# Optimization experiments

Measured on AMD Instinct MI355X. Metric: run time of the kernel, lower is better.

## Reference

```python
"""One layer of a hybrid decoder trunk with sandwich RMSNorm.

Token-mixing sub-layer: parallel branches with learned gates (Griffin/Hawk style merge).
  h = RMSNorm_pre(x); one combined input projection h @ w_in whose columns are split into
  [RWKV-7 r,k,v + decay / in-context-rate / gate low-rank downs | S5 input u | two per-channel gates].
  Branch A: RWKV-7 time mixing (data-dependent decay, vector-valued delta-rule state).
  Branch B: S5 diagonal complex SSM over channel groups of 16, 64 complex states per group,
            ZOH discretisation, associative scan, Re(C s) + D u, then GELU + sigmoid GLU.
  Each branch -> D_MODEL via its own projection, merged as sigmoid(gA)*A + sigmoid(gB)*B,
  then one output projection; post-RMSNorm output added to the residual.
Channel sub-layer: gated MLP with a causal depthwise conv (width 3) between up-projection and
  activation; sandwich RMSNorm.
Input x: (BATCH, SEQ, D_MODEL) float32; output: (BATCH, SEQ, D_MODEL).
"""
import math
import jax, jax.numpy as jnp
from jax import lax

D_MODEL = 1024
BATCH = 8
SEQ = 4096
DEPTH = 1

RWKV_WIDTH = D_MODEL // 2
RWKV_HEAD = 64
RWKV_HEADS = RWKV_WIDTH // RWKV_HEAD
DECAY_RANK = 64
AAA_RANK = 64
GATE_RANK = 128
RWKV_SPLITS = (RWKV_WIDTH, 2 * RWKV_WIDTH, 3 * RWKV_WIDTH,
               3 * RWKV_WIDTH + DECAY_RANK, 3 * RWKV_WIDTH + DECAY_RANK + AAA_RANK)
N_RWKV_COLS = 3 * RWKV_WIDTH + DECAY_RANK + AAA_RANK + GATE_RANK
LNX_EPS = 64e-5
S5_WIDTH = D_MODEL // 2
S5_GROUP = 16
S5_GROUPS = S5_WIDTH // S5_GROUP
S5_STATE = 64
STEP_MIN = 1e-3
STEP_MAX = 1e-1
N_IN_COLS = N_RWKV_COLS + S5_WIDTH + 2 * D_MODEL
D_FF = 256 * ((8 * D_MODEL // 3 + 255) // 256)
CONV_WIDTH = 3
NORM_EPS = 1e-6


def rms_norm(x, g):
    xf = x.astype(jnp.float32)
    y = xf * lax.rsqrt(jnp.mean(xf * xf, axis=-1, keepdims=True) + NORM_EPS)
    return y.astype(x.dtype) * g


def token_shift(p, mu):
    prev = jnp.pad(p, ((0, 0), (1, 0), (0, 0)))[:, :-1]
    return p + (prev - p) * mu


def wkv7_scan(r, decay, k, v, a_vec, b_vec):
    bsz, _, nh, n = r.shape

    def step(S, inp):
        r_t, w_t, k_t, v_t, a_t, b_t = inp
        sa = jnp.einsum('bhij,bhj->bhi', S, a_t)
        S = (S * w_t[:, :, None, :] + sa[..., None] * b_t[:, :, None, :]
             + v_t[..., None] * k_t[:, :, None, :])
        return S, jnp.einsum('bhij,bhj->bhi', S, r_t)

    xs = tuple(jnp.moveaxis(t, 1, 0) for t in (r, decay, k, v, a_vec, b_vec))
    S0 = jnp.zeros((bsz, nh, n, n), jnp.float32)
    _, ys = lax.scan(step, S0, xs)
    return jnp.moveaxis(ys, 0, 1)


def rwkv7_branch(p, mu, w0, w2, a0, a2, g2, k_k, k_a, r_k, lnx_w, lnx_b):
    dtype = p.dtype
    f32 = jnp.float32
    bsz, L, _ = p.shape
    p = token_shift(p.astype(f32), mu.astype(f32))
    r, k, v, wd, ad, gd = jnp.split(p, RWKV_SPLITS, axis=-1)
    w = -jax.nn.softplus(-(w0 + jnp.tanh(wd) @ w2)) - 0.5
    decay = jnp.exp(-jnp.exp(w))
    a = jax.nn.sigmoid(a0 + ad @ a2)
    g = jax.nn.sigmoid(gd) @ g2
    hs = (bsz, L, RWKV_HEADS, RWKV_HEAD)
    kk = (k * k_k).reshape(hs)
    kk = kk / jnp.maximum(jnp.linalg.norm(kk, axis=-1, keepdims=True), 1e-12)
    k = k * (1.0 + (a - 1.0) * k_a)
    rh, kh, vh = r.reshape(hs), k.reshape(hs), v.reshape(hs)
    ah = a.reshape(hs)
    y = wkv7_scan(rh, decay.reshape(hs), kh, vh, -kk, kk * ah)
    mean = jnp.mean(y, axis=-1, keepdims=True)
    var = jnp.mean(jnp.square(y - mean), axis=-1, keepdims=True)
    y = ((y - mean) * lax.rsqrt(var + LNX_EPS)).reshape(bsz, L, RWKV_WIDTH) * lnx_w + lnx_b
    bonus = jnp.sum(rh * kh * r_k, axis=-1, keepdims=True) * vh
    y = (y + bonus.reshape(bsz, L, RWKV_WIDTH)) * g
    return y.astype(dtype)


def s5_combine(left, right):
    a_i, b_i = left
    a_j, b_j = right
    return a_j * a_i, a_j * b_i + b_j


def s5_branch(u, a_re, a_im, b_re, b_im, c_re, c_im, d, log_step, w_glu, b_glu):
    f32 = jnp.float32
    bsz, L, _ = u.shape
    lam = lax.complex(a_re.astype(f32), a_im.astype(f32))
    dt = jnp.exp(log_step.astype(f32))[:, None]
    a_bar = jnp.exp(lam * dt)
    b_bar = ((a_bar - 1.0) / lam)[..., None] * lax.complex(b_re.astype(f32), b_im.astype(f32))
    c = lax.complex(c_re.astype(f32), c_im.astype(f32))
    ug = u.astype(f32).reshape(bsz, L, S5_GROUPS, S5_GROUP)
    bu = jnp.einsum('gpc,blgc->blgp', b_bar, ug.astype(jnp.complex64))
    a_elems = jnp.broadcast_to(a_bar, (1, L, S5_GROUPS, S5_STATE))
    _, states = lax.associative_scan(s5_combine, (a_elems, bu), axis=1)
    y = jnp.real(jnp.einsum('gcp,blgp->blgc', c, states)) + d.astype(f32).reshape(S5_GROUPS, S5_GROUP) * ug
    y = jax.nn.gelu(y.reshape(bsz, L, S5_WIDTH)).astype(u.dtype)
    return y * jax.nn.sigmoid(y @ w_glu + b_glu)


def conv_ffn(h, w_up, conv_w, conv_b, w_down):
    L = h.shape[1]
    z = h @ w_up
    zp = jnp.pad(z, ((0, 0), (CONV_WIDTH - 1, 0), (0, 0)))
    z = conv_b + sum(conv_w[j] * zp[:, j:j + L] for j in range(CONV_WIDTH))
    gate, val = jnp.split(z, 2, axis=-1)
    return (jax.nn.gelu(gate) * val) @ w_down


def setup_inputs(seed: int = 0) -> dict:
    key = jax.random.key(seed)
    ks = jax.random.split(key, 40)
    f32 = jnp.float32
    Ld, W, G, P, C, F = DEPTH, RWKV_WIDTH, S5_GROUPS, S5_STATE, S5_GROUP, D_FF

    def nrm(k, shape, scale):
        return jax.random.normal(k, shape, f32) * scale

    def gain(k, shape):
        return 1.0 + 0.05 * jax.random.normal(k, shape, f32)

    n = jnp.arange(P, dtype=f32)
    return {
        'x': nrm(ks[0], (BATCH, SEQ, D_MODEL), 1.0),
        'norm_mix_pre': gain(ks[1], (Ld, D_MODEL)),
        'norm_mix_post': gain(ks[2], (Ld, D_MODEL)),
        'norm_ffn_pre': gain(ks[3], (Ld, D_MODEL)),
        'norm_ffn_post': gain(ks[4], (Ld, D_MODEL)),
        'w_in': nrm(ks[5], (Ld, D_MODEL, N_IN_COLS), D_MODEL ** -0.5),
        'b_gate': nrm(ks[6], (Ld, 2 * D_MODEL), 0.02),
        'rwkv_shift_mu': jax.random.uniform(ks[7], (Ld, N_RWKV_COLS), f32, 0.0, 1.0),
        'rwkv_w0': jax.random.uniform(ks[8], (Ld, W), f32, -6.0, -1.0),
        'rwkv_w2': nrm(ks[9], (Ld, DECAY_RANK, W), 0.1 * DECAY_RANK ** -0.5),
        'rwkv_a0': nrm(ks[10], (Ld, W), 0.1),
        'rwkv_a2': nrm(ks[11], (Ld, AAA_RANK, W), 0.1 * AAA_RANK ** -0.5),
        'rwkv_g2': nrm(ks[12], (Ld, GATE_RANK, W), GATE_RANK ** -0.5),
        'rwkv_k_k': 0.85 + 0.05 * jax.random.normal(ks[13], (Ld, W), f32),
        'rwkv_k_a': gain(ks[14], (Ld, W)),
        'rwkv_r_k': nrm(ks[15], (Ld, RWKV_HEADS, RWKV_HEAD), 0.3),
        'rwkv_lnx_w': gain(ks[16], (Ld, W)),
        'rwkv_lnx_b': nrm(ks[17], (Ld, W), 0.02),
        's5_a_re': -0.5 + 0.01 * jax.random.normal(ks[18], (Ld, G, P), f32),
        's5_a_im': math.pi * n + 0.01 * jax.random.normal(ks[19], (Ld, G, P), f32),
        's5_b_re': nrm(ks[20], (Ld, G, P, C), (2 * C) ** -0.5),
        's5_b_im': nrm(ks[21], (Ld, G, P, C), (2 * C) ** -0.5),
        's5_c_re': nrm(ks[22], (Ld, G, C, P), P ** -0.5),
        's5_c_im': nrm(ks[23], (Ld, G, C, P), P ** -0.5),
        's5_d': nrm(ks[24], (Ld, S5_WIDTH), 1.0),
        's5_log_step': jax.random.uniform(ks[25], (Ld, G), f32, math.log(STEP_MIN), math.log(STEP_MAX)),
        's5_w_glu': nrm(ks[26], (Ld, S5_WIDTH, S5_WIDTH), S5_WIDTH ** -0.5),
        's5_b_glu': nrm(ks[27], (Ld, S5_WIDTH), 0.02),
        'w_branch_rwkv': nrm(ks[28], (Ld, W, D_MODEL), W ** -0.5),
        'w_branch_s5': nrm(ks[29], (Ld, S5_WIDTH, D_MODEL), S5_WIDTH ** -0.5),
        'w_out': nrm(ks[30], (Ld, D_MODEL, D_MODEL), D_MODEL ** -0.5),
        'ffn_w_up': nrm(ks[31], (Ld, D_MODEL, 2 * F), D_MODEL ** -0.5),
        'ffn_conv_w': nrm(ks[32], (Ld, CONV_WIDTH, 2 * F), CONV_WIDTH ** -0.5),
        'ffn_conv_b': nrm(ks[33], (Ld, 2 * F), 0.02),
        'ffn_w_down': nrm(ks[34], (Ld, F, D_MODEL), F ** -0.5),
    }


def reference(x, norm_mix_pre, norm_mix_post, norm_ffn_pre, norm_ffn_post, w_in, b_gate,
              rwkv_shift_mu, rwkv_w0, rwkv_w2, rwkv_a0, rwkv_a2, rwkv_g2, rwkv_k_k, rwkv_k_a,
              rwkv_r_k, rwkv_lnx_w, rwkv_lnx_b, s5_a_re, s5_a_im, s5_b_re, s5_b_im, s5_c_re,
              s5_c_im, s5_d, s5_log_step, s5_w_glu, s5_b_glu, w_branch_rwkv, w_branch_s5, w_out,
              ffn_w_up, ffn_conv_w, ffn_conv_b, ffn_w_down):
    for l in range(DEPTH):
        h = rms_norm(x, norm_mix_pre[l])
        proj = h @ w_in[l]
        p_rwkv = proj[..., :N_RWKV_COLS]
        u_s5 = proj[..., N_RWKV_COLS:N_RWKV_COLS + S5_WIDTH]
        gates = jax.nn.sigmoid(proj[..., N_RWKV_COLS + S5_WIDTH:] + b_gate[l])
        g_rwkv, g_s5 = jnp.split(gates, 2, axis=-1)
        o_rwkv = rwkv7_branch(p_rwkv, rwkv_shift_mu[l], rwkv_w0[l], rwkv_w2[l], rwkv_a0[l],
                              rwkv_a2[l], rwkv_g2[l], rwkv_k_k[l], rwkv_k_a[l], rwkv_r_k[l],
                              rwkv_lnx_w[l], rwkv_lnx_b[l]) @ w_branch_rwkv[l]
        o_s5 = s5_branch(u_s5, s5_a_re[l], s5_a_im[l], s5_b_re[l], s5_b_im[l], s5_c_re[l],
                         s5_c_im[l], s5_d[l], s5_log_step[l], s5_w_glu[l], s5_b_glu[l]) @ w_branch_s5[l]
        mixed = (g_rwkv * o_rwkv + g_s5 * o_s5) @ w_out[l]
        x = x + rms_norm(mixed, norm_mix_post[l])
        h = rms_norm(x, norm_ffn_pre[l])
        f = conv_ffn(h, ffn_w_up[l], ffn_conv_w[l], ffn_conv_b[l], ffn_w_down[l])
        x = x + rms_norm(f, norm_ffn_post[l])
    return x
```

## Files before the change

kernel.hip:

```cpp
#include <hip/hip_runtime.h>
#include <cstdio>
#include <cstdint>

#define LAS __attribute__((address_space(3)))
#define GAS __attribute__((address_space(1)))
typedef unsigned short bf16_t;
typedef short bf16x8 __attribute__((ext_vector_type(8)));
typedef float f32x4 __attribute__((ext_vector_type(4)));
typedef float f32x2 __attribute__((ext_vector_type(2)));
typedef unsigned u32x4 __attribute__((ext_vector_type(4)));
typedef unsigned u32x2 __attribute__((ext_vector_type(2)));
typedef GAS unsigned gu32;

constexpr int T = 32768, SEQ = 4096, NB = 8, D = 1024, NIN = 4352, NRW = 1792, RW = 512, FF = 2816, FH = 1408;
constexpr int NHEAD = 8, HD = 64, NCH = 64  , NUNIT = NB * NHEAD * NCH;
constexpr int S5G = 32, S5ROWS = T / 16, UGLD = 384;

constexpr size_t MiB = 1u << 20;
constexpr size_t WS_CTL = 0, CTL_ZERO_BYTES = 1 * MiB;
constexpr size_t WS_WIN = 1 * MiB;
constexpr size_t WS_WUP = WS_WIN + (size_t)NIN * D * 2;
constexpr size_t WS_WDN = WS_WUP + (size_t)2 * FF * D * 2;
constexpr size_t WS_WOUT = WS_WDN + (size_t)D * FF * 2;
constexpr size_t WS_WBRS = WS_WOUT + (size_t)D * D * 2;
// ... 569 lines not shown
            u32x2 pp[2][2];
#pragma unroll
            for (int bj = 0; bj < 2; ++bj)
#pragma unroll
                for (int n = 0; n < 2; ++n) { pp[bj][n].x = 0u; pp[bj][n].y = 0u; }
            if (m > 0) {
#pragma unroll
                for (int bj = 0; bj < 2; ++bj)
#pragma unroll
                    for (int n = 0; n < 2; ++n) pp[bj][n] = zp[ai][bj][m - 1][n];
            } else if (blk > 0) {
                if (fr >= 14) {
#pragma unroll
                    for (int bj = 0; bj < 2; ++bj)
#pragma unroll
                        for (int n = 0; n < 2; ++n) pp[bj][n] = *(LAS const u32x2*)(EX + (((wc * 4 + blk - 1) * 2 + (fr - 14)) * 32 + bj * 16 + fq * 4 + n * 2)); }
            } else if (k > 0) {
                if (fr >= 14) {
                    const unsigned long long* hz = HZ + ((size_t)((u.pm - 1) * 22 + u.pn) * 8 + wc * 2 + (fr - 14)) * 32;
#pragma unroll
                    for (int bj = 0; bj < 2; ++bj)
#pragma unroll
                        for (int n = 0; n < 2; ++n) { unsigned long long x0, x1; unsigned sp_ = 0;
                            for (;;) { x0 = __hip_atomic_load(hz + bj * 16 + fq * 4 + n * 2, RLX_AGENT); x1 = __hip_atomic_load(hz + bj * 16 + fq * 4 + n * 2 + 1, RLX_AGENT);
                                if ((x0 >> 32) == 1ull && (x1 >> 32) == 1ull) break; __builtin_amdgcn_s_sleep(2); if (++sp_ > (1u << 20)) { __hip_atomic_store(tmo, 1u, RLX_AGENT); break; } }
                            pp[bj][n].x = (unsigned)x0; pp[bj][n].y = (unsigned)x1; } }
            }
            u32x2 outp[2];
#pragma unroll
            for (int n = 0; n < 2; ++n) {
                const u32x2 zg = zp[ai][0][m][n], zv = zp[ai][1][m][n], pg = pp[0][n], pv = pp[1][n];
                u32x2 g1, g2, v1, v2;
                g1.x = dppk<0x111>(dppu<0x10F>(pg.x), zg.x); g1.y = dppk<0x111>(dppu<0x10F>(pg.y), zg.y); g2.x = dppk<0x112>(dppu<0x10E>(pg.x), zg.x); g2.y = dppk<0x112>(dppu<0x10E>(pg.y), zg.y);
                v1.x = dppk<0x111>(dppu<0x10F>(pv.x), zv.x); v1.y = dppk<0x111>(dppu<0x10F>(pv.y), zv.y); v2.x = dppk<0x112>(dppu<0x10E>(pv.x), zv.x); v2.y = dppk<0x112>(dppu<0x10E>(pv.y), zv.y);
                f32x2 o2[2];
#pragma unroll
                for (int e = 0; e < 2; ++e) {
                    const unsigned w0g = e ? zg.y : zg.x, w1g = e ? g1.y : g1.x, w2g = e ? g2.y : g2.x, w0v = e ? zv.y : zv.x, w1v = e ? v1.y : v1.x, w2v = e ? v2.y : v2.x;
                    const f32x2 z0g = {bf_lo(w0g), bf_hi(w0g)}, z1g = {bf_lo(w1g), bf_hi(w1g)}, z2g = {bf_lo(w2g), bf_hi(w2g)}, z0v = {bf_lo(w0v), bf_hi(w0v)}, z1v = {bf_lo(w1v), bf_hi(w1v)}, z2v = {bf_lo(w2v), bf_hi(w2v)};
                    const f32x2 kg0 = {wg[n][0][2 * e], wg[n][0][2 * e + 1]}, kg1 = {wg[n][1][2 * e], wg[n][1][2 * e + 1]}, kg2 = {wg[n][2][2 * e], wg[n][2][2 * e + 1]}, kb = {bg[n][2 * e], bg[n][2 * e + 1]};
                    const f32x2 kv0 = {wv[n][0][2 * e], wv[n][0][2 * e + 1]}, kv1 = {wv[n][1][2 * e], wv[n][1][2 * e + 1]}, kv2 = {wv[n][2][2 * e], wv[n][2][2 * e + 1]}, kc = {bv[n][2 * e], bv[n][2 * e + 1]};
                    const f32x2 cg = kb + kg0 * z2g + kg1 * z1g + kg2 * z0g, cv = kc + kv0 * z2v + kv1 * z1v + kv2 * z0v;
                    const f32x2 t = cg * cg, q = t * (f32x2){-0.1029432f, -0.1029432f} + (f32x2){-2.3022082f, -2.3022082f}, pw = cg * q;
                    const f32x2 ex = {__builtin_amdgcn_exp2f(pw.x), __builtin_amdgcn_exp2f(pw.y)}, dn = ex + (f32x2){1.f, 1.f};
                    const f32x2 rc = {__builtin_amdgcn_rcpf(dn.x), __builtin_amdgcn_rcpf(dn.y)};
                    o2[e] = (cg * cv) * rc; }
                const float o[4] = {o2[0].x, o2[0].y, o2[1].x, o2[1].y};
                outp[n].x = cvt_pk_bf16(o[0], o[1]); outp[n].y = cvt_pk_bf16(o[2], o[3]);
            }
            const int r = 128 * ai + 64 * wr + 16 * m + fr;
            { u32x4 w4; w4.x = outp[0].x; w4.y = outp[0].y; w4.z = outp[1].x; w4.w = outp[1].y; *(u32x4*)(ACT + ((size_t)(b * SEQ + t0 + r)) * FF + ch0) = w4; }
            __builtin_amdgcn_sched_barrier(0);
        }
    }
};
struct EpiRowStat {
    static constexpr bool PERM = true, HAS_MID = false; bf16_t* O; float* STAT; int mid_t;
    __device__ __forceinline__ void mid(f32x4 (&)[2][2][4][2], const pg8::Unit&, int, int, int, int) const {}
    __device__ __forceinline__ void operator()(const f32x4 (&acc)[2][2][4][2], const pg8::Unit& u, int wr, int wc, int fr, int fq) const {
#pragma unroll
        for (int ai = 0; ai < 2; ++ai)
#pragma unroll
            for (int m = 0; m < 4; ++m) { const int row = u.pm * 256 + ai * 128 + wr * 64 + m * 16 + fr; float s = 0.f;
#pragma unroll
                for (int bj = 0; bj < 2; ++bj) { const int col = u.pn * 256 + bj * 128 + wc * 32 + 8 * fq; const f32x4 v0 = acc[ai][bj][m][0], v1 = acc[ai][bj][m][1]; u32x4 w;
                    s += (v0[0] * v0[0] + v0[1] * v0[1]) + (v0[2] * v0[2] + v0[3] * v0[3]) + (v1[0] * v1[0] + v1[1] * v1[1]) + (v1[2] * v1[2] + v1[3] * v1[3]);
                    w.x = cvt_pk_bf16(v0[0], v0[1]); w.y = cvt_pk_bf16(v0[2], v0[3]); w.z = cvt_pk_bf16(v1[0], v1[1]); w.w = cvt_pk_bf16(v1[2], v1[3]);
                    __builtin_nontemporal_store(w, (u32x4*)(O + (size_t)row * D + col)); }
                s += __shfl_xor(s, 16); s += __shfl_xor(s, 32);
                if (fq == 0) STAT[(size_t)row * 16 + u.pn * 4 + wc] = s; }
    }
};
struct EpiSloc {
    static constexpr bool PERM = false, HAS_MID = false; float* SL; int mid_t;
    __device__ __forceinline__ void mid(f32x4 (&)[2][2][4][2], const pg8::Unit&, int, int, int, int) const {}
    __device__ __forceinline__ void operator()(const f32x4 (&acc)[2][2][4][2], const pg8::Unit& u, int wr, int wc, int fr, int fq) const {
#pragma unroll
        for (int ai = 0; ai < 2; ++ai)
#pragma unroll
            for (int m = 0; m < 4; ++m) { const int row = u.pm * 256 + ai * 128 + wr * 64 + m * 16 + fr; float* p = SL + ((size_t)u.pn * S5ROWS + row) * 128 + wc * 32 + 4 * fq;
                *(f32x4*)(p) = acc[ai][0][m][0]; *(f32x4*)(p + 16) = acc[ai][0][m][1]; }
    }
};
struct S5Order {
    const bf16_t* UG; const bf16_t* Bt; int ldb, G, c;
    __device__ bool next(int i, pg8::Unit& u) const { const int L = i * G + c; if (L >= S5G * 8) return false; const int g = L >> 3; u.pm = L & 7; u.pn = g;
        u.a = (const char*)(UG + ((size_t)g * S5ROWS + u.pm * 256) * UGLD); u.b = (const char*)(Bt + (size_t)g * 256 * ldb); return true; }
};

constexpr int LW = 72;
constexpr int SLOT = 64 * LW * 2;
#define SL(i) ((i) * SLOT)
#define BAR_LDS() do { asm volatile("s_waitcnt lgkmcnt(0)" ::: "memory"); __builtin_amdgcn_s_barrier(); asm volatile("" ::: "memory"); } while (0)
struct LdsMat { LAS const unsigned char* p; int ld; __device__ __forceinline__ bf16x8 frag(int row, int k) const { return *(LAS const bf16x8*)(p + ((size_t)row * ld + k) * 2); } };
struct GlbMat { const bf16_t* p; int ld; __device__ __forceinline__ bf16x8 frag(int row, int k) const { return *(const bf16x8*)(p + (size_t)row * ld + k); } };
template <int KD, class YM, class XM, class EPI>
__device__ __forceinline__ void mm64(const YM& Y, const XM& X, int wid, int lane, const EPI& epi) {
    asm volatile("" : "+v"(lane), "+s"(wid));
    const int at = wid >> 1, bt0 = (wid & 1) * 2, fr = lane & 15, fq = lane >> 4;
    f32x4 acc[2] = {(f32x4){0.f, 0.f, 0.f, 0.f}, (f32x4){0.f, 0.f, 0.f, 0.f}};
#pragma unroll
    for (int s = 0; s < KD / 32; ++s) {
        const bf16x8 yf = Y.frag(16 * at + fr, 32 * s + 8 * fq);
#pragma unroll
        for (int bi = 0; bi < 2; ++bi) { const bf16x8 xf = X.frag(16 * (bt0 + bi) + fr, 32 * s + 8 * fq);
            acc[bi] = __builtin_amdgcn_mfma_f32_16x16x32_bf16(xf, yf, acc[bi], 0, 0, 0); }
    }
#pragma unroll
    for (int bi = 0; bi < 2; ++bi) epi(16 * at + fr, 16 * (bt0 + bi) + 4 * fq, acc[bi]);
}
__device__ __forceinline__ void ld_yf(const LdsMat& Y, int at, int fr, int fq, bf16x8 (&y)[2]) {
#pragma unroll
    for (int s = 0; s < 2; ++s) y[s] = Y.frag(16 * at + fr, 32 * s + 8 * fq);
}
__device__ __forceinline__ void ld_xf(const LdsMat& X, int bt0, int fr, int fq, bf16x8 (&x)[2][2]) {
#pragma unroll
    for (int s = 0; s < 2; ++s)
#pragma unroll
        for (int bi = 0; bi < 2; ++bi) x[s][bi] = X.frag(16 * (bt0 + bi) + fr, 32 * s + 8 * fq);
}
__device__ __forceinline__ void mm_f(const bf16x8 (&y)[2], const bf16x8 (&x)[2][2], f32x4 (&acc)[2]) {
#pragma unroll
    for (int bi = 0; bi < 2; ++bi) acc[bi] = (f32x4){0.f, 0.f, 0.f, 0.f};
#pragma unroll
    for (int s = 0; s < 2; ++s)
#pragma unroll
        for (int bi = 0; bi < 2; ++bi) acc[bi] = __builtin_amdgcn_mfma_f32_16x16x32_bf16(x[s][bi], y[s], acc[bi], 0, 0, 0);
}
template <int KD>
__device__ __forceinline__ void preload_x(const GlbMat& X, int wid, int lane, bf16x8 (&xf)[KD / 32][2]) {
    const int bt0 = (wid & 1) * 2, fr = lane & 15, fq = lane >> 4;
#pragma unroll
    for (int s = 0; s < KD / 32; ++s)
#pragma unroll
        for (int bi = 0; bi < 2; ++bi) xf[s][bi] = X.frag(16 * (bt0 + bi) + fr, 32 * s + 8 * fq);
}
template <int KD, class YM, class EPI>
__device__ __forceinline__ void mm64_pre(const YM& Y, const bf16x8 (&xf)[KD / 32][2], int wid, int lane, const EPI& epi) {
    const int at = wid >> 1, bt0 = (wid & 1) * 2, fr = lane & 15, fq = lane >> 4;
    f32x4 acc[2] = {(f32x4){0.f, 0.f, 0.f, 0.f}, (f32x4){0.f, 0.f, 0.f, 0.f}};
#pragma unroll
    for (int s = 0; s < KD / 32; ++s) {
        const bf16x8 yf = Y.frag(16 * at + fr, 32 * s + 8 * fq);
#pragma unroll
        for (int bi = 0; bi < 2; ++bi) acc[bi] = __builtin_amdgcn_mfma_f32_16x16x32_bf16(xf[s][bi], yf, acc[bi], 0, 0, 0);
    }
#pragma unroll
    for (int bi = 0; bi < 2; ++bi) epi(16 * at + fr, 16 * (bt0 + bi) + 4 * fq, acc[bi]);
}
__device__ __forceinline__ void st_lds4(LAS unsigned char* base, int a, int b0, f32x4 v) { u32x2 w; w.x = cvt_pk_bf16(v[0], v[1]); w.y = cvt_pk_bf16(v[2], v[3]); *(LAS u32x2*)(base + ((size_t)a * LW + b0) * 2) = w; }
__device__ __forceinline__ f32x4 ld_lds4(LAS const unsigned char* base, int a, int b0) { const u32x2 w = *(LAS const u32x2*)(base + ((size_t)a * LW + b0) * 2); return (f32x4){bf_lo(w.x), bf_hi(w.x), bf_lo(w.y), bf_hi(w.y)}; }
__device__ __forceinline__ void st_glb4p(bf16_t* base, int a, int b0, f32x4 v) { u32x2 w; w.x = cvt_pk_bf16(v[0], v[1]); w.y = cvt_pk_bf16(v[2], v[3]); __builtin_nontemporal_store(w, (u32x2*)(base + (size_t)a * GLD + b0)); }
__device__ __forceinline__ void st_glb4(bf16_t* base, int a, int b0, f32x4 v) { u32x2 w; w.x = cvt_pk_bf16(v[0], v[1]); w.y = cvt_pk_bf16(v[2], v[3]); __builtin_nontemporal_store(w, (u32x2*)(base + (size_t)a * 64 + b0)); }

struct PrePf { u32x4 qa[3], qp[3], ra[4], rp[4], wt[4]; };
template <int PART>
__device__ __forceinline__ void rwkv_pre_fetch(Frame& F, int unit, bool lr_first, PrePf& P, int tid) {
    const int bh = unit >> 6, c = unit & 63, b = bh >> 3, h = bh & 7;
    const int t = tid >> 3, jb = tid & 7, j0 = jb * 8;
    const int tg = b * SEQ + c * 64 + t;
    const bool hasprev = (c * 64 + t) > 0;
    const bf16_t* prow = (const bf16_t*)(F.ws + WS_PR) + (size_t)tg * NRW; const bf16_t* pprv = hasprev ? prow - NRW : prow;
    if constexpr (PART != 1) {
#pragma unroll
        for (int seg = 0; seg < 3; ++seg) { const int col = seg * 512 + h * 64 + j0; P.qa[seg] = *(const u32x4*)(prow + col); P.qp[seg] = *(const u32x4*)(pprv + col); }
    }
// ... 237 lines not shown
                st_lds4(L + SL(2), a, b0, cW[bi] + eW[bi]);
                f32x4 v = cG[bi];
#pragma unroll
                for (int e = 0; e < 4; ++e) v[e] += (b0 + e == a) ? 1.f : 0.f;
                st_lds4(L + SL(4), a, b0, v * gdiag); }
        }
        BAR_LDS();
        const LdsMat HkT{L + SL(sHk), LW};
        mm64<64>(VTm, HkT, wid, lane, [&](int a, int b0, f32x4 v) { st_lds4(L + SL(9), a, b0, v); });
        __builtin_nontemporal_store(*(LAS const u32x4*)(L + SL(1) + ((size_t)crow * LW + cch * 8) * 2), (u32x4*)(QRT + crow * 64 + cch * 8));
        __builtin_nontemporal_store(*(LAS const u32x4*)(L + SL(2) + ((size_t)crow * LW + cch * 8) * 2), (u32x4*)(WYT + crow * 64 + cch * 8));
        __builtin_nontemporal_store(*(LAS const u32x4*)(L + SL(4) + (size_t)tid * 16), (u32x4*)GTg + tid);
        if (tid < 64) __builtin_nontemporal_store(*(LAS const u32x4*)(L + SL(4) + (size_t)(512 + tid) * 16), (u32x4*)GTg + 512 + tid);
        if (next_unit < NUNIT) rwkv_pre_put_w(L, P, tid);
        BAR_LDS();
        __builtin_nontemporal_store(*(LAS const u32x4*)(L + SL(9) + (size_t)tid * 16), (u32x4*)Hg + tid);
        if (tid < 64) __builtin_nontemporal_store(*(LAS const u32x4*)(L + SL(9) + (size_t)(512 + tid) * 16), (u32x4*)Hg + 512 + tid);
    }
}

constexpr int RS_SLOT = 12 * 1024;
constexpr int RS_DEPTH = 8, RS_AHEAD = 6;
__device__ __forceinline__ void rwkv_scan_block(Frame& F, int item) {
    const int bh = item >> 2, qi = item & 3, lane = F.lane, fr = lane & 15, fq = lane >> 4, wid = F.wave;
    const char* GTg = (const char*)(F.dout + DO_GT) + (size_t)bh * 64 * (64 * GLD * 2);
    const char* Hg = (const char*)(F.dout + DO_H) + (size_t)bh * 64 * (64 * GLD * 2) + (size_t)qi * (16 * GLD * 2);
    bf16_t* SST = (bf16_t*)(F.dout + DO_SST) + (size_t)bh * 64 * 4096;
    LAS unsigned char* L = F.lds;
    auto issue = [&](int c) {
        if (wid >= 1) {
            LAS unsigned char* slot = L + (c & (RS_DEPTH - 1)) * RS_SLOT;
#pragma unroll
            for (int k = 0; k < 2; ++k) { const int pc = (wid - 1) + 7 * k;
                if (pc < 12) {
                    const char* src;
                    if (pc < 9) src = GTg + (size_t)c * (64 * GLD * 2) + pc * 1024 + lane * 16;
                    else { int off = (pc - 9) * 1024 + lane * 16; off = off > 2304 - 16 ? 2304 - 16 : off; src = Hg + (size_t)c * (64 * GLD * 2) + off; }
                    __builtin_amdgcn_global_load_lds((const unsigned*)src, (LAS unsigned*)(slot + pc * 1024), 16, 0, 0); } }
        }
    };
    f32x4 acc[4];
#pragma unroll
    for (int mt = 0; mt < 4; ++mt) acc[mt] = (f32x4){0.f, 0.f, 0.f, 0.f};
#pragma unroll 1
    for (int c = 0; c < RS_AHEAD; ++c) issue(c);
#pragma unroll 1
    for (int c = 0; c < NCH; ++c) {
        if (c + RS_AHEAD < NCH) issue(c + RS_AHEAD);
        if (c + RS_AHEAD < NCH) { if (wid >= 1 && wid <= 5) asm volatile("s_waitcnt vmcnt(12)" ::: "memory"); else if (wid >= 6) asm volatile("s_waitcnt vmcnt(6)" ::: "memory"); }
        else if (wid >= 1) asm volatile("s_waitcnt vmcnt(0)" ::: "memory");
        __builtin_amdgcn_s_barrier(); asm volatile("" ::: "memory");
        if (wid == 0) {
            LAS const unsigned char* slot = L + (c & (RS_DEPTH - 1)) * RS_SLOT;
            u32x2 ga[4][2][2], hv[4];
#pragma unroll
            for (int mt = 0; mt < 4; ++mt) {
#pragma unroll
                for (int s = 0; s < 2; ++s)
#pragma unroll
                    for (int hh = 0; hh < 2; ++hh) ga[mt][s][hh] = *(LAS const u32x2*)(slot + ((16 * mt + fr) * GLD + 16 * (2 * s + hh) + 4 * fq) * 2);
                hv[mt] = *(LAS const u32x2*)(slot + 9216 + (fr * GLD + 16 * mt + 4 * fq) * 2); }
            bf16_t* Sc = SST + (size_t)c * 4096; u32x2 sp[4];
#pragma unroll
            for (int mt = 0; mt < 4; ++mt) { sp[mt].x = cvt_pk_bf16(acc[mt][0], acc[mt][1]); sp[mt].y = cvt_pk_bf16(acc[mt][2], acc[mt][3]);
                *(u32x2*)(Sc + (size_t)(16 * qi + fr) * 64 + 16 * mt + 4 * fq) = sp[mt]; }
            bf16x8 sb[2];
#pragma unroll
            for (int s = 0; s < 2; ++s) { u32x4 w; w.x = sp[2 * s].x; w.y = sp[2 * s].y; w.z = sp[2 * s + 1].x; w.w = sp[2 * s + 1].y; sb[s] = __builtin_bit_cast(bf16x8, w); }
#pragma unroll
            for (int mt = 0; mt < 4; ++mt) { f32x4 a = (f32x4){bf_lo(hv[mt].x), bf_hi(hv[mt].x), bf_lo(hv[mt].y), bf_hi(hv[mt].y)};
#pragma unroll
                for (int s = 0; s < 2; ++s) { u32x4 w; w.x = ga[mt][s][0].x; w.y = ga[mt][s][0].y; w.z = ga[mt][s][1].x; w.w = ga[mt][s][1].y;
                    a = __builtin_amdgcn_mfma_f32_16x16x32_bf16(__builtin_bit_cast(bf16x8, w), sb[s], a, 0, 0, 0); }
                acc[mt] = a; }
            asm volatile("s_waitcnt lgkmcnt(0)" ::: "memory");
        }
    }
    asm volatile("s_waitcnt vmcnt(0)" ::: "memory");
    __builtin_amdgcn_s_barrier(); asm volatile("" ::: "memory");
}
__device__ __forceinline__ void s5_scan_block(Frame& F, int gb) {
    const int g = gb >> 3, b = gb & 7, p = F.lane, w = F.wave;
    const float* aL = (const float*)(F.ws + WS_AL) + g * 128; const float ar = aL[2 * p], ai = aL[2 * p + 1];
    const float* SLc = (const float*)(F.ws + WS_SLOC) + ((size_t)g * S5ROWS + b * 256 + 32 * w) * 128 + 2 * p;
    bf16_t* UG = (bf16_t*)(F.ws + WS_UG) + ((size_t)g * S5ROWS + b * 256 + 32 * w) * UGLD + 256 + 2 * p;
    LAS float* E = (LAS float*)(F.lds);
    f32x2 l[32];
#pragma unroll
    for (int k = 0; k < 32; ++k) l[k] = *(const f32x2*)(SLc + (size_t)k * 128);
    float sr = 0.f, si = 0.f;
#pragma unroll
    for (int k = 0; k < 32; ++k) { const float nr = ar * sr - ai * si + l[k].x, ni = ar * si + ai * sr + l[k].y; l[k].x = sr; l[k].y = si; sr = nr; si = ni; }
    E[(w * 64 + p) * 2] = sr; E[(w * 64 + p) * 2 + 1] = si;
    float pr = ar, pi = ai;
#pragma unroll
    for (int q = 0; q < 5; ++q) { const float nr = pr * pr - pi * pi, ni = 2.f * pr * pi; pr = nr; pi = ni; }
    asm volatile("s_waitcnt lgkmcnt(0)" ::: "memory"); __builtin_amdgcn_s_barrier(); asm volatile("" ::: "memory");
    float cr = 0.f, ci = 0.f;
#pragma unroll
    for (int w2 = 0; w2 < 7; ++w2) { if (w2 < w) { const float er = E[(w2 * 64 + p) * 2], ei = E[(w2 * 64 + p) * 2 + 1]; const float nr = pr * cr - pi * ci + er, ni = pr * ci + pi * cr + ei; cr = nr; ci = ni; } }
#pragma unroll
    for (int k = 0; k < 32; ++k) { *(unsigned*)(UG + (size_t)k * UGLD) = cvt_pk_bf16(l[k].x + cr, l[k].y + ci); const float nr = ar * cr - ai * ci, ni = ar * ci + ai * cr; cr = nr; ci = ni; }
    asm volatile("s_waitcnt lgkmcnt(0)" ::: "memory"); __builtin_amdgcn_s_barrier(); asm volatile("" ::: "memory");
}
struct OutY { bf16x8 yq[2], yw[2]; u32x2 gv[4]; float bon; };
__device__ __forceinline__ void rwkv_out_loady(Frame& F, int unit, int at, OutY& Lq) {
    const int lane = F.lane, fr = lane & 15, fq = lane >> 4;
    const int bh = unit >> 6, c = unit & 63, b = bh >> 3, h = bh & 7;
    const bf16_t* QRT = (const bf16_t*)(F.ws + WS_QRT) + (size_t)unit * 4096; const bf16_t* WYT = (const bf16_t*)(F.ws + WS_WYT) + (size_t)unit * 4096;
#pragma unroll
    for (int s = 0; s < 2; ++s) { Lq.yq[s] = __builtin_nontemporal_load((const bf16x8*)(QRT + (size_t)(16 * at + fr) * 64 + 32 * s + 8 * fq)); Lq.yw[s] = __builtin_nontemporal_load((const bf16x8*)(WYT + (size_t)(16 * at + fr) * 64 + 32 * s + 8 * fq)); }
    const int tl = c * 64 + 16 * at + fr, tg = b * SEQ + tl;
    const bf16_t* gb = (const bf16_t*)(F.ws + WS_GBUF) + (size_t)tg * RW + h * 64;
    Lq.bon = ((const float*)(F.ws + WS_BONUS))[(size_t)tg * 8 + h];
#pragma unroll
    for (int bt = 0; bt < 4; ++bt) { const int i0 = 16 * bt + 4 * fq; Lq.gv[bt] = *(const u32x2*)(gb + i0); }
}
__device__ __forceinline__ void rwkv_out_comp(Frame& F, int unit, int at, const bf16x8 (&xs)[2][4], const bf16x8 (&xv)[2][4], const OutY& Lq) {
    const int lane = F.lane, fr = lane & 15, fq = lane >> 4;
    const int bh = unit >> 6, c = unit & 63, b = bh >> 3, h = bh & 7;
    f32x4 lw[4], lb[4];
#pragma unroll
    for (int bt = 0; bt < 4; ++bt) { const int i0 = 16 * bt + 4 * fq; lw[bt] = *(const f32x4*)(F.in[I_LNW] + h * 64 + i0); lb[bt] = *(const f32x4*)(F.in[I_LNB] + h * 64 + i0); }
    f32x4 bv4[4];
    {
        const unsigned bb = cvt_pk_bf16(Lq.bon, Lq.bon); const bool mine = fq == 2 * (at & 1) + (fr >> 3); const int jw = (fr & 7) >> 1; const unsigned half = (fr & 1) ? (bb & 0xffff0000u) : (bb & 0xffffu);
        u32x4 dw; dw.x = (mine && jw == 0) ? half : 0u; dw.y = (mine && jw == 1) ? half : 0u; dw.z = (mine && jw == 2) ? half : 0u; dw.w = (mine && jw == 3) ? half : 0u;
        const bf16x8 df = __builtin_bit_cast(bf16x8, dw);
#pragma unroll
        for (int bt = 0; bt < 4; ++bt) bv4[bt] = __builtin_amdgcn_mfma_f32_16x16x32_bf16((at >> 1) ? xv[1][bt] : xv[0][bt], df, (f32x4){0.f, 0.f, 0.f, 0.f}, 0, 0, 0);
    }
    f32x4 acc[4];
#pragma unroll
    for (int bt = 0; bt < 4; ++bt) acc[bt] = (f32x4){0.f, 0.f, 0.f, 0.f};
#pragma unroll
    for (int s = 0; s < 2; ++s)
#pragma unroll
        for (int bt = 0; bt < 4; ++bt) {
            acc[bt] = __builtin_amdgcn_mfma_f32_16x16x32_bf16(xs[s][bt], Lq.yq[s], acc[bt], 0, 0, 0);
            acc[bt] = __builtin_amdgcn_mfma_f32_16x16x32_bf16(xv[s][bt], Lq.yw[s], acc[bt], 0, 0, 0); }
    float s1 = 0.f;
#pragma unroll
    for (int bt = 0; bt < 4; ++bt) s1 += (acc[bt][0] + acc[bt][1]) + (acc[bt][2] + acc[bt][3]);
    s1 += __shfl_xor(s1, 16); s1 += __shfl_xor(s1, 32);
    const float mean = s1 * (1.f / 64.f); float s2 = 0.f;
#pragma unroll
    for (int bt = 0; bt < 4; ++bt) { const f32x4 d = acc[bt] - mean; s2 += (d[0] * d[0] + d[1] * d[1]) + (d[2] * d[2] + d[3] * d[3]); }
    s2 += __shfl_xor(s2, 16); s2 += __shfl_xor(s2, 32);
    const float rstd = __builtin_amdgcn_rsqf(s2 * (1.f / 64.f) + 64e-5f);
    const int tl = c * 64 + 16 * at + fr, tg = b * SEQ + tl;
    bf16_t* YRS = (bf16_t*)(F.dout + DO_YRS) + (size_t)tg * D + h * 64;
#pragma unroll
    for (int bt = 0; bt < 4; ++bt) { const int i0 = 16 * bt + 4 * fq;
        const u32x2 gv = Lq.gv[bt];
        const float gg[4] = {bf_lo(gv.x), bf_hi(gv.x), bf_lo(gv.y), bf_hi(gv.y)};
        float o[4];
#pragma unroll
        for (int e = 0; e < 4; ++e) o[e] = ((acc[bt][e] - mean) * rstd * lw[bt][e] + lb[bt][e] + bv4[bt][e]) * gg[e];
        u32x2 w; w.x = cvt_pk_bf16(o[0], o[1]); w.y = cvt_pk_bf16(o[2], o[3]); *(u32x2*)(YRS + i0) = w; }
}
__device__ __forceinline__ void rwkv_out_units(Frame& F) {
    const int lane = F.lane, fr = lane & 15, fq = lane >> 4;
    for (int unit = F.vcu * NWAVES + F.wave; unit < NUNIT; unit += F.G * NWAVES) {
        const bf16_t* VT = (const bf16_t*)(F.ws + WS_VT) + (size_t)unit * 4096; const bf16_t* SST = (const bf16_t*)(F.dout + DO_SST) + (size_t)unit * 4096;
        bf16x8 xs[2][4], xv[2][4]; OutY A, B;
#pragma unroll
        for (int s = 0; s < 2; ++s)
#pragma unroll
            for (int bt = 0; bt < 4; ++bt) { xs[s][bt] = __builtin_nontemporal_load((const bf16x8*)(SST + (size_t)(16 * bt + fr) * 64 + 32 * s + 8 * fq)); xv[s][bt] = __builtin_nontemporal_load((const bf16x8*)(VT + (size_t)(16 * bt + fr) * 64 + 32 * s + 8 * fq)); }
        rwkv_out_loady(F, unit, 0, A); rwkv_out_loady(F, unit, 1, B); __builtin_amdgcn_sched_barrier(0);
        rwkv_out_comp(F, unit, 0, xs, xv, A); __builtin_amdgcn_sched_barrier(0); rwkv_out_loady(F, unit, 2, A); __builtin_amdgcn_sched_barrier(0);
        rwkv_out_comp(F, unit, 1, xs, xv, B); __builtin_amdgcn_sched_barrier(0); rwkv_out_loady(F, unit, 3, B); __builtin_amdgcn_sched_barrier(0);
// ... 41 lines not shown
        int mm[2] = {m0, (m0 + NGW < T) ? m0 + NGW : m0};
        f32x4 xv[2][4]; u32x2 mw[2][4], fw[2][4]; float s1[2], s2[2];
#pragma unroll
        for (int q = 0; q < 2; ++q) { s1[q] = (lane < 16) ? ST1[(size_t)mm[q] * 16 + lane] : 0.f; s2[q] = (lane < 16) ? ST2[(size_t)mm[q] * 16 + lane] : 0.f;
#pragma unroll
            for (int j = 0; j < 4; ++j) { const int col = 256 * j + 4 * lane; xv[q][j] = __builtin_nontemporal_load((const f32x4*)(F.in[I_X] + (size_t)mm[q] * D + col));
                mw[q][j] = __builtin_nontemporal_load((const u32x2*)(MX + (size_t)mm[q] * D + col)); fw[q][j] = __builtin_nontemporal_load((const u32x2*)(FB + (size_t)mm[q] * D + col)); } }
#pragma unroll
        for (int q = 0; q < 2; ++q) {
            const float rstd1 = __builtin_amdgcn_rsqf(wave_sum(s1[q]) * (1.f / D) + 1e-6f), rstd3 = __builtin_amdgcn_rsqf(wave_sum(s2[q]) * (1.f / D) + 1e-6f);
#pragma unroll
            for (int j = 0; j < 4; ++j) { const int col = 256 * j + 4 * lane; f32x4 o;
                o.x = xv[q][j].x + bf_lo(mw[q][j].x) * rstd1 * gp[j].x; o.y = xv[q][j].y + bf_hi(mw[q][j].x) * rstd1 * gp[j].y; o.z = xv[q][j].z + bf_lo(mw[q][j].y) * rstd1 * gp[j].z; o.w = xv[q][j].w + bf_hi(mw[q][j].y) * rstd1 * gp[j].w;
                o.x += bf_lo(fw[q][j].x) * rstd3 * gq[j].x; o.y += bf_hi(fw[q][j].x) * rstd3 * gq[j].y; o.z += bf_lo(fw[q][j].y) * rstd3 * gq[j].z; o.w += bf_hi(fw[q][j].y) * rstd3 * gq[j].w;
                __builtin_nontemporal_store(o, (f32x4*)(OUT + (size_t)mm[q] * D + col)); }
        }
    }
}

#ifndef MK_PER_PHASE
#define MK_PER_PHASE 0
#endif
constexpr int NPHASE = 12;
struct Args { const float* in[35]; float* out; unsigned char* ws; int ph_lo, ph_hi; };
static_assert(sizeof(Args) == 35 * 8 + 8 + 8 + 8, "Args has no padding");

__device__ __forceinline__ bool phase_begin(Frame& F) { unsigned long long z = 0; asm volatile("" : "+s"(z), "+v"(F.tid)); F.ws = F.ws0 + z; F.dout = F.dout0 + z;     F.lane = F.tid & 63; F.wave = __builtin_amdgcn_readfirstlane(F.tid >> 6); return true; }
__global__ void __launch_bounds__(NWAVES * 64, 2) fwd_kernel(Args args) {
    extern __shared__ __attribute__((aligned(16))) unsigned char lds_raw[];
    Frame F;
    F.lds = (LAS unsigned char*)lds_raw;
    F.MISC = (volatile LAS unsigned*)(F.lds + MISC_OFF);
    F.tid = threadIdx.x; F.lane = F.tid & 63; F.wave = __builtin_amdgcn_readfirstlane(F.tid >> 6);
    F.G = gridDim.x; { const int bx = blockIdx.x; F.vcu = (F.G % 8 == 0) ? (bx % 8) * (F.G / 8) + bx / 8 : bx; }
    F.ws0 = args.ws; F.dout0 = (unsigned char*)args.out; F.ws = F.ws0; F.dout = F.dout0; F.ctl = (gu32*)(args.ws + WS_CTL);
    F.in = (InTab)__builtin_amdgcn_kernarg_segment_ptr();
    for (int u = F.tid; u < (LDS_BYTES - LDSCTL_OFF) / 4; u += NWAVES * 64) ((LAS unsigned*)(F.lds + LDSCTL_OFF))[u] = 0u;
    __syncthreads();
    XcdBarrier bar; bar.bar = (unsigned*)(F.ctl + CW_BAR); bar.x = 0; bar.st = nullptr;
    if (!MK_PER_PHASE) bar = xcd_barrier_post((unsigned*)(F.ctl + CW_BAR), F.MISC + 8);
    const int lo = args.ph_lo, hi = args.ph_hi;
#ifndef PHMASK
#define PHMASK 0xffffffffu
#endif
#define IN(k) (((PHMASK >> (k)) & 1u) && lo <= (k) && (k) < hi && phase_begin(F))
#ifndef REPMASK
#define REPMASK 0u
#endif
#define REPS(k) ((((REPMASK) >> (k)) & 1u) ? 2 : 1)
#define PH(k) for (int rep_ = 0; rep_ < REPS(k); ++rep_, (rep_ < REPS(k) ? xcd_barrier(bar) : (void)0))
#define INQ(k) (lo <= (k) && (k) < hi)
#define SEAM(k) do { if (INQ(k) && INQ((k) + 1)) xcd_barrier(bar); } while (0)
#define WSB(off) ((bf16_t*)(F.ws + (off)))
    const int bx = (int)blockIdx.x;

    PH(0) if (IN(0)) { p0_prologue(F); }
    SEAM(0);
    PH(1) if (IN(1)) {
        pg8::Gemm g{D, D, D, 0}; pg8::StaticOrder S; S.init(WSB(WS_XN), WSB(WS_WIN), D, D, T, NIN, F.G, bx);
        EpiInProj E{WSB(WS_PR), WSB(WS_UG), WSB(WS_GATES), F.in[I_BGATE], 0};
        pg8::gemm_phase<EpiInProj, pg8::StaticOrder, true>(F.lds, g, S, E, F.tid);
        { const int rem = ((T / 256) * (NIN / 256)) % F.G;
          if (rem == 0) p0_late_mats(F, bx * NWAVES + F.wave, F.G * NWAVES); else if (bx >= rem) p0_late_mats(F, (bx - rem) * NWAVES + F.wave, (F.G - rem) * NWAVES); }
    }
    SEAM(1);
    PH(2) if (IN(2)) {
        PrePf pf;
        if (F.vcu < NB * NCH) { rwkv_pre_fetch<2>(F, (((F.vcu >> 6) * NHEAD) << 6) + (F.vcu & 63), true, pf, F.tid); rwkv_pre_put_w(F.lds, pf, F.tid); }
        {
            LAS f32x4* TB = (LAS f32x4*)(F.lds + XTRA_OFF + 4096);
            if (F.tid < NRW / 4) TB[F.tid] = ((const f32x4*)F.in[I_MU])[F.tid];
            const int pq = F.tid >> 7, pi = F.tid & 127;
            const float* psrc = pq == 0 ? F.in[I_W0] : pq == 1 ? F.in[I_A0] : pq == 2 ? F.in[I_KK] : F.in[I_KA];
            TB[NRW / 4 + F.tid] = ((const f32x4*)psrc)[pi];
            if (F.tid < 128) TB[NRW / 4 + 512 + F.tid] = ((const f32x4*)F.in[I_RK])[F.tid];
            BAR_LDS();
        }
        for (int pc = F.vcu; pc < NB * NCH; pc += F.G) {
#pragma unroll 1
            for (int hh = 0; hh < NHEAD; ++hh) { const int bq = pc >> 6, cq = pc & 63, u = ((bq * NHEAD + hh) << 6) + cq;
                const int un = (hh < NHEAD - 1) ? u + 64 : ((pc + F.G < NB * NCH) ? ((((pc + F.G) >> 6) * NHEAD) << 6) + ((pc + F.G) & 63) : NUNIT);
                rwkv_pre_unit(F, u, un, hh == 0, hh == NHEAD - 1, pf); } }
        BAR_LDS();
        pg8::Gemm g{256, UGLD, 256, 0}; S5Order S{WSB(WS_UG), WSB(WS_B1A), 256, F.G, bx};
        EpiSloc E{(float*)(F.ws + WS_SLOC), 0};
        pg8::gemm_phase<EpiSloc, S5Order, true>(F.lds, g, S, E, F.tid);
    }
    SEAM(2);
    PH(3) if (IN(3)) {
        for (int gb = F.vcu; gb < S5G * NB; gb += F.G) s5_scan_block(F, gb);
        for (int it = F.vcu; it < NB * NHEAD * 4; it += F.G) rwkv_scan_block(F, it);
    }
    SEAM(3);
    PH(4) if (IN(4)) {
        rwkv_out_units(F);
        VM_WAIT(); __syncthreads();
        pg8::Gemm g{384, UGLD, 384, 0}; S5Order S{WSB(WS_UG), WSB(WS_B1B), 384, F.G, bx};
        pg8::EpiGen8<FS5Out> E{FS5Out{WSB(WS_YSP)}, 0};
        pg8::gemm_phase<pg8::EpiGen8<FS5Out>, S5Order, true>(F.lds, g, S, E, F.tid);
    }
    SEAM(4);
    PH(5) if (IN(5)) {
        pg8::Gemm g{RW, RW, RW, 1}; pg8::StaticOrder S; S.init(WSB(WS_YSP), WSB(WS_WGLU), RW, RW, T, RW, F.G, bx); S.tstepA = (size_t)16 * 256 * 2;
        EpiGlu E{WSB(WS_YSP), (bf16_t*)(F.dout + DO_YRS), F.in[I_BGLU], 0};
        pg8::gemm_phase<EpiGlu, pg8::StaticOrder, true>(F.lds, g, S, E, F.tid);
    }
    SEAM(5);
    PH(6) if (IN(6)) {
        pg8::Gemm g{D, D, D, 0}; pg8::StaticOrder S; S.init((const bf16_t*)(F.dout + DO_YRS), WSB(WS_WBRS), D, D, T, D, F.G, bx);
        EpiMerge E{WSB(WS_GATES), WSB(WS_MERGED), RW / 64};
        pg8::gemm_phase<EpiMerge, pg8::StaticOrder, true>(F.lds, g, S, E, F.tid);
    }
    SEAM(6);
    PH(7) if (IN(7)) {
        pg8::Gemm g{D, D, D, 0}; pg8::StaticOrder S; S.init(WSB(WS_MERGED), WSB(WS_WOUT), D, D, T, D, F.G, bx);
        EpiRowStat E{WSB(WS_MIXED), (float*)(F.ws + WS_STAT1), 0};
        pg8::gemm_phase<EpiRowStat, pg8::StaticOrder, false>(F.lds, g, S, E, F.tid);
    }
    SEAM(7);
    PH(8) if (IN(8)) { p8_rows(F);
        for (size_t i = (size_t)bx * 512 + F.tid; i < HZ_BYTES / 16; i += (size_t)F.G * 512) ((u32x4*)(F.ws + WS_HZ))[i] = (u32x4){0u, 0u, 0u, 0u}; }
    SEAM(8);
    PH(9) if (IN(9)) {
        pg8::Gemm g{D, D, D, 0}; UpOrder S{WSB(WS_H2), WSB(WS_WUP), F.G, bx};
        EpiConvAct E{WSB(WS_ACT), F.in[I_CONVW], F.in[I_CONVB], (LAS unsigned*)(F.lds + XTRA_OFF), (unsigned long long*)(F.ws + WS_HZ), (unsigned*)(F.ctl + 2), 0};
        pg8::gemm_phase<EpiConvAct, UpOrder, true>(F.lds, g, S, E, F.tid);
    }
    SEAM(9);
    PH(10) if (IN(10)) {
        pg8::Gemm g{FF, FF, FF, 0}; pg8::StaticOrder S; S.init(WSB(WS_ACT), WSB(WS_WDN), FF, FF, T, D, F.G, bx);
        EpiRowStat E{WSB(WS_F), (float*)(F.ws + WS_STAT2), 0};
        pg8::gemm_phase<EpiRowStat, pg8::StaticOrder, false>(F.lds, g, S, E, F.tid);
    }
    SEAM(10);
    if (IN(11)) p12_rows(F);
#undef IN
#undef INQ
#undef SEAM
#undef WSB
}

extern "C" void kernel_launch(void* const* d_in, const int* in_sizes, int n_in, void* d_out, int out_size, void* d_ws, size_t ws_size, hipStream_t stream) {
    static int grid = 0;
    if (grid == 0) {
        if (n_in != 35 || in_sizes[0] != T * D || out_size != T * D || ws_size < WS_END) { fprintf(stderr, "kernel_launch: unexpected shapes: n_in %d in0 %d out %d ws %zu (need %zu)\n", n_in, n_in > 0 ? in_sizes[0] : -1, out_size, ws_size, (size_t)WS_END); grid = -1; return; }
        int dev = 0, cus = 0, per_cu = 0;
        if (hipGetDevice(&dev) != hipSuccess || hipDeviceGetAttribute(&cus, hipDeviceAttributeMultiprocessorCount, dev) != hipSuccess) { fprintf(stderr, "kernel_launch: device query failed\n"); grid = -1; return; }
        if (hipFuncSetAttribute((const void*)fwd_kernel, hipFuncAttributeMaxDynamicSharedMemorySize, LDS_BYTES) != hipSuccess) { fprintf(stderr, "kernel_launch: hipFuncSetAttribute failed\n"); grid = -1; return; }
        if (hipOccupancyMaxActiveBlocksPerMultiprocessor(&per_cu, (const void*)fwd_kernel, NWAVES * 64, LDS_BYTES) != hipSuccess || per_cu < 1) fprintf(stderr, "kernel_launch: occupancy query reports %d blocks per CU\n", per_cu);
        (void)hipGetLastError();
        grid = cus;
    }
    if (grid < 0) return;
    if (hipMemsetAsync((char*)d_ws + WS_CTL, 0, CTL_ZERO_BYTES, stream) != hipSuccess) { fprintf(stderr, "kernel_launch: memset failed\n"); return; }
    Args a{};
    for (int i = 0; i < 35; ++i) a.in[i] = (const float*)d_in[i];
    a.out = (float*)d_out; a.ws = (unsigned char*)d_ws;
#if MK_PER_PHASE
    for (int ph = 0; ph < NPHASE; ++ph) { a.ph_lo = ph; a.ph_hi = ph + 1; hipLaunchKernelGGL(fwd_kernel, dim3(grid), dim3(NWAVES * 64), LDS_BYTES, stream, a); }
#else
    a.ph_lo = 0; a.ph_hi = NPHASE;
    hipLaunchKernelGGL(fwd_kernel, dim3(grid), dim3(NWAVES * 64), LDS_BYTES, stream, a);
#endif
    const hipError_t le = hipPeekAtLastError();
    if (le != hipSuccess) fprintf(stderr, "kernel_launch: launch failed: %s\n", hipGetErrorName(le));
}
```

Before: 1.399 ms.

## Fuse S5 input GEMM with block scan through LDS instead of global scratch

After: 1.388 ms. No clear change (-0.7%).

```diff
diff --git a/kernel.hip b/kernel.hip
--- a/kernel.hip
+++ b/kernel.hip
@@ -675,6 +675,24 @@
                 *(f32x4*)(p) = acc[ai][0][m][0]; *(f32x4*)(p + 16) = acc[ai][0][m][1]; }
     }
 };
+struct EpiSlocLds {
+    static constexpr bool PERM = false, HAS_MID = false; LAS float* SL; int mid_t;
+    __device__ __forceinline__ void mid(f32x4 (&)[2][2][4][2], const pg8::Unit&, int, int, int, int) const {}
+    __device__ __forceinline__ void operator()(const f32x4 (&acc)[2][2][4][2], const pg8::Unit&, int wr, int wc, int fr, int fq) const {
+        asm volatile("s_waitcnt vmcnt(0)" ::: "memory"); __builtin_amdgcn_s_barrier(); asm volatile("" ::: "memory");
+#pragma unroll
+        for (int ai = 0; ai < 2; ++ai)
+#pragma unroll
+            for (int m = 0; m < 4; ++m) { const int row = ai * 128 + wr * 64 + m * 16 + fr;
+#pragma unroll
+                for (int n = 0; n < 2; ++n) *(LAS f32x4*)(SL + row * 128 + (((wc * 8 + 4 * n + fq) ^ (row & 15)) << 2)) = acc[ai][0][m][n]; }
+    }
+};
+struct S5One {
+    const bf16_t* UG; const bf16_t* Bt; int ldb, gb;
+    __device__ bool next(int i, pg8::Unit& u) const { if (i > 0) return false; const int g = gb >> 3; u.pm = gb & 7; u.pn = g;
+        u.a = (const char*)(UG + ((size_t)g * S5ROWS + u.pm * 256) * UGLD); u.b = (const char*)(Bt + (size_t)g * 256 * ldb); return true; }
+};
 struct S5Order {
     const bf16_t* UG; const bf16_t* Bt; int ldb, G, c;
     __device__ bool next(int i, pg8::Unit& u) const { const int L = i * G + c; if (L >= S5G * 8) return false; const int g = L >> 3; u.pm = L & 7; u.pn = g;
@@ -1078,12 +1096,12 @@
 __device__ __forceinline__ void s5_scan_block(Frame& F, int gb) {
     const int g = gb >> 3, b = gb & 7, p = F.lane, w = F.wave;
     const float* aL = (const float*)(F.ws + WS_AL) + g * 128; const float ar = aL[2 * p], ai = aL[2 * p + 1];
-    const float* SLc = (const float*)(F.ws + WS_SLOC) + ((size_t)g * S5ROWS + b * 256 + 32 * w) * 128 + 2 * p;
     bf16_t* UG = (bf16_t*)(F.ws + WS_UG) + ((size_t)g * S5ROWS + b * 256 + 32 * w) * UGLD + 256 + 2 * p;
-    LAS float* E = (LAS float*)(F.lds);
+    LAS float* E = (LAS float*)(F.lds + XTRA_OFF);
+    LAS const float* SLl = (LAS const float*)F.lds;
     f32x2 l[32];
 #pragma unroll
-    for (int k = 0; k < 32; ++k) l[k] = *(const f32x2*)(SLc + (size_t)k * 128);
+    for (int k = 0; k < 32; ++k) { const int row = 32 * w + k; l[k] = *(LAS const f32x2*)(SLl + row * 128 + ((((p >> 1) ^ (row & 15)) << 2) | ((p & 1) << 1))); }
     float sr = 0.f, si = 0.f;
 #pragma unroll
     for (int k = 0; k < 32; ++k) { const float nr = ar * sr - ai * si + l[k].x, ni = ar * si + ai * sr + l[k].y; l[k].x = sr; l[k].y = si; sr = nr; si = ni; }
@@ -1291,13 +1309,14 @@
                 const int un = (hh < NHEAD - 1) ? u + 64 : ((pc + F.G < NB * NCH) ? ((((pc + F.G) >> 6) * NHEAD) << 6) + ((pc + F.G) & 63) : NUNIT);
                 rwkv_pre_unit(F, u, un, hh == 0, hh == NHEAD - 1, pf); } }
         BAR_LDS();
-        pg8::Gemm g{256, UGLD, 256, 0}; S5Order S{WSB(WS_UG), WSB(WS_B1A), 256, F.G, bx};
-        EpiSloc E{(float*)(F.ws + WS_SLOC), 0};
-        pg8::gemm_phase<EpiSloc, S5Order, true>(F.lds, g, S, E, F.tid);
     }
     SEAM(2);
     PH(3) if (IN(3)) {
-        for (int gb = F.vcu; gb < S5G * NB; gb += F.G) s5_scan_block(F, gb);
+        for (int gb = F.vcu; gb < S5G * NB; gb += F.G) {
+            pg8::Gemm g{256, UGLD, 256, 0}; S5One S{WSB(WS_UG), WSB(WS_B1A), 256, gb}; EpiSlocLds E{(LAS float*)F.lds, 0};
+            pg8::gemm_phase<EpiSlocLds, S5One, true>(F.lds, g, S, E, F.tid);
+            asm volatile("s_waitcnt lgkmcnt(0)" ::: "memory"); __builtin_amdgcn_s_barrier(); asm volatile("" ::: "memory");
+            s5_scan_block(F, gb); }
         for (int it = F.vcu; it < NB * NHEAD * 4; it += F.G) rwkv_scan_block(F, it);
     }
     SEAM(3);
```
